# Optimization experiments

Hardware: AMD Instinct MI355X
Metric: run time of the kernel (lower is better)

Reference implementation:

```python
import functools
import jax, jax.numpy as jnp
from jax import lax
import numpy as np

D_MODEL = 2048
BATCH = 16
SEQ = 2048
DEPTH = 1
DEC_BATCH = 32
DEC_SEQ = 4
PAST_LEN = 16384
PAGE_SIZE = 128

ATT_HEADS = 8
KV_HEADS = 2
HEAD_DIM = 128
GROUP = ATT_HEADS // KV_HEADS
ROT_DIM = HEAD_DIM // 4
ROPE_THETA = 500000.0
IDX_HEADS = 16
IDX_DIM = 64
IDX_ROT_DIM = IDX_DIM // 4
IDX_SCALE = (IDX_HEADS ** -0.5) * (IDX_DIM ** -0.5)
TOPK_MAX = 256
Q_BLOCK = 128
SSM_WIDTH = 512
SSM_GROUP = 16
SSM_GROUPS = SSM_WIDTH // SSM_GROUP
SSM_STATE = 64
D_FF = 5504
CONV_W = 3
PLE_DIM = 256
EPS = 1e-6

ATT_Q_W = ATT_HEADS * HEAD_DIM
ATT_KV_W = KV_HEADS * HEAD_DIM
IDX_Q_W = IDX_HEADS * IDX_DIM
IN_SIZES = (ATT_Q_W, ATT_KV_W, ATT_KV_W, IDX_Q_W, IDX_DIM, IDX_HEADS, SSM_WIDTH, D_MODEL, D_MODEL)
IN_SPLITS = tuple(int(s) for s in np.cumsum(IN_SIZES)[:-1])
IN_WIDTH = int(sum(IN_SIZES))


F32 = jnp.float32


def rmsnorm(x, g):
    xf = x.astype(F32)
    y = xf * lax.rsqrt(jnp.mean(xf * xf, axis=-1, keepdims=True) + EPS)
    return (y * g.astype(F32)).astype(x.dtype)


def partial_rope(x, pos, rot_dim):
    half = rot_dim // 2
    inv_freq = ROPE_THETA ** (-jnp.arange(half, dtype=F32) / half)
    ang = pos.astype(F32)[:, None] * inv_freq[None, :]
    cos = jnp.cos(ang)[:, None, :]
    sin = jnp.sin(ang)[:, None, :]
    xr = x[..., :rot_dim].astype(F32)
    x1, x2 = xr[..., :half], xr[..., half:]
    rot = jnp.concatenate([x1 * cos - x2 * sin, x2 * cos + x1 * sin], axis=-1).astype(x.dtype)
    return jnp.concatenate([rot, x[..., rot_dim:]], axis=-1)


def indexer_scores(iq, iw, ik):
    qk = jnp.einsum('bthd,bsd->bths', iq, ik, preferred_element_type=F32)
    return jnp.einsum('bth,bths->bts', iw.astype(F32), jax.nn.relu(qk))


def sparse_attend(q, k_sel, v_sel, valid):
    B, T = q.shape[0], q.shape[1]
    qg = q.reshape(B, T, KV_HEADS, GROUP, HEAD_DIM)
    s = jnp.einsum('btgrd,btkgd->btgrk', qg, k_sel, preferred_element_type=F32) * (HEAD_DIM ** -0.5)
    s = jnp.where(valid[:, :, None, None, :], s, -jnp.inf)
    p = jax.nn.softmax(s, axis=-1)
    o = jnp.einsum('btgrk,btkgd->btgrd', p.astype(v_sel.dtype), v_sel)
    return o.reshape(B, T, ATT_Q_W)


def gather_rows(src, idx):
    return jax.vmap(lambda s, i: s[i])(src, idx)


def prompt_sparse_attention(q, k, v, iq, ik, iw):
    B, T = q.shape[0], q.shape[1]
    topk = min(TOPK_MAX, T // 4)
    n_blk = T // Q_BLOCK
    key_pos = jnp.arange(T)

    def block(i):
        t0 = i * Q_BLOCK
        qb = lax.dynamic_slice_in_dim(q, t0, Q_BLOCK, axis=1)
        iqb = lax.dynamic_slice_in_dim(iq, t0, Q_BLOCK, axis=1)
        iwb = lax.dynamic_slice_in_dim(iw, t0, Q_BLOCK, axis=1)
        qpos = t0 + jnp.arange(Q_BLOCK)
        sc = indexer_scores(iqb, iwb, ik)
        sc = jnp.where((key_pos[None, :] <= qpos[:, None])[None], sc, -jnp.inf)
        _, idx = lax.top_k(sc, topk)
        valid = idx <= qpos[None, :, None]
        return sparse_attend(qb, gather_rows(k, idx), gather_rows(v, idx), valid)

    out = lax.map(block, jnp.arange(n_blk))
    return jnp.transpose(out, (1, 0, 2, 3)).reshape(B, T, ATT_Q_W)


def sample_sparse_attention(q, k, v, iq, ik, iw, cache_k, cache_v, cache_ik, page_table):
    B, T = q.shape[0], q.shape[1]
    past = page_table.shape[1] * PAGE_SIZE
    L = past + T
    topk = min(TOPK_MAX, L // 4)
    ik_past = cache_ik[page_table].reshape(B, past, IDX_DIM)
    ik_all = jnp.concatenate([ik_past, ik.astype(ik_past.dtype)], axis=1)
    qpos = past + jnp.arange(T)
    key_pos = jnp.arange(L)
    sc = indexer_scores(iq, iw, ik_all)
    sc = jnp.where((key_pos[None, :] <= qpos[:, None])[None], sc, -jnp.inf)
    _, idx = lax.top_k(sc, topk)
    valid = idx <= qpos[None, :, None]
    in_past = idx < past
    pidx = jnp.minimum(idx, past - 1)
    phys = jnp.take_along_axis(page_table, (pidx // PAGE_SIZE).reshape(B, -1), axis=1).reshape(pidx.shape)
    rows = phys * PAGE_SIZE + pidx % PAGE_SIZE
    flat_k = cache_k.reshape(-1, KV_HEADS, HEAD_DIM)
    flat_v = cache_v.reshape(-1, KV_HEADS, HEAD_DIM)
    nidx = jnp.clip(idx - past, 0, T - 1)
    sel = in_past[..., None, None]
    k_sel = jnp.where(sel, flat_k[rows], gather_rows(k, nidx).astype(flat_k.dtype))
    v_sel = jnp.where(sel, flat_v[rows], gather_rows(v, nidx).astype(flat_v.dtype))
    return sparse_attend(q.astype(k_sel.dtype), k_sel, v_sel, valid).astype(q.dtype)


def complex_affine_combine(e1, e2):
    a1r, a1i, b1r, b1i = e1
    a2r, a2i, b2r, b2i = e2
    ar = a2r * a1r - a2i * a1i
    ai = a2r * a1i + a2i * a1r
    br = a2r * b1r - a2i * b1i + b2r
    bi = a2r * b1i + a2i * b1r + b2i
    return (ar, ai, br, bi)


def s5_branch(u, s0_re, s0_im, lw):
    B, T = u.shape[0], u.shape[1]
    ug = u.reshape(B, T, SSM_GROUPS, SSM_GROUP).astype(F32)
    a_re = lw['ssm_a_re'].astype(F32)
    a_im = lw['ssm_a_im'].astype(F32)
    dt = jnp.exp(lw['ssm_log_dt'].astype(F32))[:, None]
    mag = jnp.exp(a_re * dt)
    ang = a_im * dt
    ab_re, ab_im = mag * jnp.cos(ang), mag * jnp.sin(ang)
    den = a_re * a_re + a_im * a_im
    f_re = ((ab_re - 1.0) * a_re + ab_im * a_im) / den
    f_im = (ab_im * a_re - (ab_re - 1.0) * a_im) / den
    b_re = lw['ssm_b_re'].astype(F32)
    b_im = lw['ssm_b_im'].astype(F32)
    bb_re = f_re[..., None] * b_re - f_im[..., None] * b_im
    bb_im = f_re[..., None] * b_im + f_im[..., None] * b_re
    bu_re = jnp.einsum('btgc,gnc->btgn', ug, bb_re)
    bu_im = jnp.einsum('btgc,gnc->btgn', ug, bb_im)
    a_seq_re = jnp.broadcast_to(ab_re[None, None], (1, T, SSM_GROUPS, SSM_STATE))
    a_seq_im = jnp.broadcast_to(ab_im[None, None], (1, T, SSM_GROUPS, SSM_STATE))
    acum_re, acum_im, s_re, s_im = lax.associative_scan(
        complex_affine_combine, (a_seq_re, a_seq_im, bu_re, bu_im), axis=1)
    x0r = s0_re.astype(F32)[:, None]
    x0i = s0_im.astype(F32)[:, None]
    s_re = s_re + acum_re * x0r - acum_im * x0i
    s_im = s_im + acum_re * x0i + acum_im * x0r
    y = (jnp.einsum('btgn,gcn->btgc', s_re, lw['ssm_c_re'].astype(F32))
         - jnp.einsum('btgn,gcn->btgc', s_im, lw['ssm_c_im'].astype(F32))
         + ug * lw['ssm_d'].astype(F32).reshape(SSM_GROUPS, SSM_GROUP))
    y = y.reshape(B, T, SSM_WIDTH).astype(u.dtype)
    z = jax.nn.gelu(y, approximate=True)
    z = z * jax.nn.sigmoid(z @ lw['w_glu'])
    return z, s_re[:, -1], s_im[:, -1]


def conv_ffn(h, conv0, lw):
    T = h.shape[1]
    up = h @ lw['w_up']
    ext = jnp.concatenate([conv0.astype(up.dtype), up], axis=1)
    cw = lw['conv_w']
    c = sum(ext[:, j:j + T] * cw[j] for j in range(CONV_W)) + lw['conv_b']
    gate, val = jnp.split(c, 2, axis=-1)
    out = (jax.nn.gelu(gate, approximate=True) * val) @ lw['w_down']
    return out, ext[:, -(CONV_W - 1):]


def decoder_layer(x, p, pos, attend, s0_re, s0_im, conv0, lw):
    B, T, _ = x.shape
    h = rmsnorm(x, lw['g_mix'])
    proj = h @ lw['w_in']
    q, k, v, iq, ik, iw, u, ga, gs = jnp.split(proj, IN_SPLITS, axis=-1)
    q = partial_rope(rmsnorm(q.reshape(B, T, ATT_HEADS, HEAD_DIM), lw['g_q']), pos, ROT_DIM)
    k = partial_rope(rmsnorm(k.reshape(B, T, KV_HEADS, HEAD_DIM), lw['g_k']), pos, ROT_DIM)
    v = v.reshape(B, T, KV_HEADS, HEAD_DIM)
    iq = partial_rope(iq.reshape(B, T, IDX_HEADS, IDX_DIM), pos, IDX_ROT_DIM)
    ik = partial_rope(ik.reshape(B, T, 1, IDX_DIM), pos, IDX_ROT_DIM).reshape(B, T, IDX_DIM)
    iw = iw * IDX_SCALE
    o_att = attend(q, k, v, iq, ik, iw)
    z, s_re, s_im = s5_branch(u, s0_re, s0_im, lw)
    merged = (jax.nn.sigmoid(ga) * (o_att @ lw['w_att_br'])
              + jax.nn.sigmoid(gs) * (z @ lw['w_ssm_br']))
    x = x + merged @ lw['w_o']
    f, conv_new = conv_ffn(rmsnorm(x, lw['g_ffn']), conv0, lw)
    x = x + f
    ple = rmsnorm(p @ lw['w_ple'], lw['g_ple'])
    x = x + jax.nn.sigmoid(rmsnorm(x, lw['g_pg']) @ lw['w_pg']) * ple
    return x, k, v, ik, s_re, s_im, conv_new


def setup_inputs(seed: int = 0) -> dict:
    key = jax.random.key(seed)
    ks = iter(jax.random.split(key, 48))

    def nrm(shape, scale):
        return jax.random.normal(next(ks), shape, F32) * scale

    n_pages = PAST_LEN // PAGE_SIZE
    n_pool = (DEC_BATCH * n_pages * 5) // 4
    page_table = jax.random.permutation(next(ks), n_pool)[:DEC_BATCH * n_pages]
    page_table = page_table.reshape(DEC_BATCH, n_pages).astype(jnp.int32)
    log_dt = jax.random.uniform(next(ks), (DEPTH, SSM_GROUPS), F32, float(np.log(1e-3)), float(np.log(1e-1)))
    a_im = jnp.pi * jnp.arange(SSM_STATE, dtype=F32)[None, None, :] + nrm((DEPTH, SSM_GROUPS, SSM_STATE), 0.01)
    return {
        'x_prompt': nrm((BATCH, SEQ, D_MODEL), 1.0),
        'x_sample': nrm((DEC_BATCH, DEC_SEQ, D_MODEL), 1.0),
        'cache_k': nrm((DEPTH, n_pool, PAGE_SIZE, KV_HEADS, HEAD_DIM), 1.0),
        'cache_v': nrm((DEPTH, n_pool, PAGE_SIZE, KV_HEADS, HEAD_DIM), 1.0),
        'cache_idx_k': nrm((DEPTH, n_pool, PAGE_SIZE, IDX_DIM), 1.0),
        'state_ssm_re': nrm((DEPTH, DEC_BATCH, SSM_GROUPS, SSM_STATE), 0.1),
        'state_ssm_im': nrm((DEPTH, DEC_BATCH, SSM_GROUPS, SSM_STATE), 0.1),
        'state_conv': nrm((DEPTH, DEC_BATCH, CONV_W - 1, 2 * D_FF), 0.5),
        'page_table': page_table,
# ... rest of the reference not shown
```

## Files before the change

### kernel.hip

```cpp
#include <hip/hip_runtime.h>
#include <cstdio>
#include <cstdint>

#define LAS __attribute__((address_space(3)))
#define GAS __attribute__((address_space(1)))
typedef unsigned short bf16_t;
typedef short bf16x8 __attribute__((ext_vector_type(8)));
typedef short bf16x4 __attribute__((ext_vector_type(4)));
typedef float f32x4 __attribute__((ext_vector_type(4)));
typedef float f32x2 __attribute__((ext_vector_type(2)));
typedef float f32x16 __attribute__((ext_vector_type(16)));
typedef unsigned u32x4 __attribute__((ext_vector_type(4)));
typedef unsigned u32x2 __attribute__((ext_vector_type(2)));
typedef unsigned long long u64;

constexpr int DM = 2048, NB = 16, SEQ = 2048, DB = 32, DT = 4, PAST = 16384, PAGE = 128, NPG = 128;
constexpr int TP = NB * SEQ, TS = DB * DT, MR = TP + TS, MP = 33024;
constexpr int NH = 8, NKV = 2, HD = 128, IH = 16, IDD = 64;
constexpr int SSMW = 512, SG = 32, SN = 64;
constexpr int DFF = 5504, DFF2 = 11008, PLE = 256;
constexpr int INW = 7248, INWP = 7424;
constexpr int C_Q = 0, C_K = 1024, C_V = 1280, C_IQ = 1536, C_IK = 2560, C_IW = 2624, C_U = 2640, C_GA = 3152, C_GS = 5200;
constexpr float EPS = 1e-6f, IDX_SCALE = 0.03125f;
constexpr int SSM_L = 32, SSM_NCH = SEQ / SSM_L;
// ... 215 lines not shown
#undef PG8_LDA
#undef PG8_LDB
#undef PG8_MMA
#undef PG8_WAIT_V
#undef PG8_WAIT_L
#undef PG8_BAR
#undef PG8_SCHED
}
}
#define EPI_ROWS_BEGIN  _Pragma("unroll") for (int ai = 0; ai < 2; ++ai) _Pragma("unroll") for (int m = 0; m < 4; ++m) { const int row = u.pm * 256 + ai * 128 + wr * 64 + m * 16 + fr;
#define EPI_ROWS_END    }
__device__ __forceinline__ u32x4 pack8(const f32x4 a, const f32x4 b) { u32x4 w; w.x = cvt_pk_bf16(a[0], a[1]); w.y = cvt_pk_bf16(a[2], a[3]); w.z = cvt_pk_bf16(b[0], b[1]); w.w = cvt_pk_bf16(b[2], b[3]); return w; }
__device__ __forceinline__ void unpack8(const u32x4 w, f32x4& a, f32x4& b) { a = (f32x4){bf_lo(w.x), bf_hi(w.x), bf_lo(w.y), bf_hi(w.y)}; b = (f32x4){bf_lo(w.z), bf_hi(w.z), bf_lo(w.w), bf_hi(w.w)}; }
__device__ __forceinline__ f32x4 sig4(const f32x4 x) { return (f32x4){sigmoidf_(x[0]), sigmoidf_(x[1]), sigmoidf_(x[2]), sigmoidf_(x[3])}; }

struct EpiStoreBf16 {
    static constexpr bool PERM = true, AFTER_DRAIN = false;
    bf16_t* O; int ldc;
    __device__ __forceinline__ void operator()(const f32x4 (&acc)[2][2][4][2], const pg8::Unit& u, int wr, int wc, int fr, int fq) const {
        const int col0 = u.pn * 256 + wc * 32 + 8 * fq;
        EPI_ROWS_BEGIN
            bf16_t* rowp = O + (size_t)row * ldc + col0;
#pragma unroll
            for (int bj = 0; bj < 2; ++bj) *(u32x4*)(rowp + bj * 128) = pack8(acc[ai][bj][m][0], acc[ai][bj][m][1]);
        EPI_ROWS_END
    }
};
struct EpiGlu {
    static constexpr bool PERM = true, AFTER_DRAIN = false;
    const bf16_t* Z; bf16_t* O; int ldc;
    __device__ __forceinline__ void operator()(const f32x4 (&acc)[2][2][4][2], const pg8::Unit& u, int wr, int wc, int fr, int fq) const {
        const int col0 = u.pn * 256 + wc * 32 + 8 * fq;
        EPI_ROWS_BEGIN
#pragma unroll
            for (int bj = 0; bj < 2; ++bj) { const size_t o = (size_t)row * ldc + col0 + bj * 128; f32x4 z0, z1; unpack8(*(const u32x4*)(Z + o), z0, z1);
                *(u32x4*)(O + o) = pack8(z0 * sig4(acc[ai][bj][m][0]), z1 * sig4(acc[ai][bj][m][1])); }
        EPI_ROWS_END
    }
};
template <bool ADD> struct EpiGate {
    static constexpr bool PERM = true, AFTER_DRAIN = false;
    const bf16_t* Gt; int ldg; bf16_t* O; int ldc;
    __device__ __forceinline__ void operator()(const f32x4 (&acc)[2][2][4][2], const pg8::Unit& u, int wr, int wc, int fr, int fq) const {
        const int col0 = u.pn * 256 + wc * 32 + 8 * fq;
        EPI_ROWS_BEGIN
#pragma unroll
            for (int bj = 0; bj < 2; ++bj) { f32x4 g0, g1; unpack8(*(const u32x4*)(Gt + (size_t)row * ldg + col0 + bj * 128), g0, g1);
                f32x4 r0 = sig4(g0) * acc[ai][bj][m][0], r1 = sig4(g1) * acc[ai][bj][m][1]; bf16_t* op = O + (size_t)row * ldc + col0 + bj * 128;
                if (ADD) { f32x4 o0, o1; unpack8(*(const u32x4*)op, o0, o1); r0 += o0; r1 += o1; }
                *(u32x4*)op = pack8(r0, r1); }
        EPI_ROWS_END
    }
};
struct EpiResid {
    static constexpr bool PERM = false, AFTER_DRAIN = false;
    const float* bp; const float* bs; float* out;
    __device__ __forceinline__ void operator()(const f32x4 (&acc)[2][2][4][2], const pg8::Unit& u, int wr, int wc, int fr, int fq) const {
        const int col0 = u.pn * 256 + wc * 32 + 4 * fq;
        EPI_ROWS_BEGIN
            if (row < MR) { const float* b = (row < TP ? bp + (size_t)row * DM : bs + (size_t)(row - TP) * DM) + col0; float* o = out + (size_t)row * DM + col0;
#pragma unroll
                for (int bj = 0; bj < 2; ++bj)
#pragma unroll
                    for (int n = 0; n < 2; ++n) *(f32x4*)(o + bj * 128 + n * 16) = *(const f32x4*)(b + bj * 128 + n * 16) + acc[ai][bj][m][n]; }
        EPI_ROWS_END
    }
};
struct EpiPg {
    static constexpr bool PERM = false, AFTER_DRAIN = false;
    float* out; const bf16_t* pr; const float* rsp; const float* gp;
    __device__ __forceinline__ void operator()(const f32x4 (&acc)[2][2][4][2], const pg8::Unit& u, int wr, int wc, int fr, int fq) const {
        const int col0 = u.pn * 256 + wc * 32 + 4 * fq;
        f32x4 gv[2][2];
#pragma unroll
        for (int bj = 0; bj < 2; ++bj)
#pragma unroll
            for (int n = 0; n < 2; ++n) gv[bj][n] = *(const f32x4*)(gp + col0 + bj * 128 + n * 16);
        EPI_ROWS_BEGIN
            if (row < MR) { const float rs = rsp[row]; float* o = out + (size_t)row * DM + col0; const bf16_t* p = pr + (size_t)row * DM + col0;
#pragma unroll
                for (int bj = 0; bj < 2; ++bj)
#pragma unroll
                    for (int n = 0; n < 2; ++n) { const u32x2 w = *(const u32x2*)(p + bj * 128 + n * 16); const f32x4 pv = (f32x4){bf_lo(w.x), bf_hi(w.x), bf_lo(w.y), bf_hi(w.y)};
                        *(f32x4*)(o + bj * 128 + n * 16) = *(const f32x4*)(o + bj * 128 + n * 16) + sig4(acc[ai][bj][m][n]) * pv * gv[bj][n] * rs; } }
        EPI_ROWS_END
    }
};
#define XB_TMO      128
#define XB_XCNT(j)  (256  + 64 * (j))
#define XB_XSUB(j)  (1280 + 64 * (j))
#define XB_XGEN(j)  (2304 + 64 * (j))
#define XB_TOP      3328
#define XB_TOPGEN   3392
#define XCD_BAR_WORDS 3456
#define XB_SPIN_CAP (1u << 18)

__device__ __forceinline__ unsigned xb_ld(unsigned* p)              { return __hip_atomic_load(p, __ATOMIC_RELAXED, __HIP_MEMORY_SCOPE_AGENT); }
__device__ __forceinline__ unsigned xb_add(unsigned* p, unsigned v) { return __hip_atomic_fetch_add(p, v, __ATOMIC_RELAXED, __HIP_MEMORY_SCOPE_AGENT); }
__device__ __forceinline__ unsigned xb_xcc_id() { return (unsigned)__builtin_amdgcn_s_getreg((3 << 11) | 20) & 0xFu; }
// ... 50 lines not shown
            asm volatile("s_waitcnt vmcnt(0)" ::: "memory");
        }
    }
    __syncthreads();
}
__device__ __forceinline__ void cexp_d(double re, double im, int k, double& ore, double& oim) {
    const double sc = 1.0 / (double)(1ull << k); const double zr = re * sc, zi = im * sc;
    double tr = 1.0, ti = 0.0, sr = 1.0, si = 0.0;
#pragma unroll 1
    for (int n = 1; n <= 12; ++n) { const double inv = 1.0 / (double)n; const double nr = (tr * zr - ti * zi) * inv, ni = (tr * zi + ti * zr) * inv; tr = nr; ti = ni; sr += tr; si += ti; }
#pragma unroll 1
    for (int i = 0; i < k; ++i) { const double nr = sr * sr - si * si, ni = 2.0 * sr * si; sr = nr; si = ni; }
    ore = sr; oim = si;
}

__device__ __forceinline__ void transpose_item(const float* __restrict__ W, int K, int N, bf16_t* __restrict__ WT, int nblk, LAS float* scr, int item, int lane) {
    const int kb = item / nblk, nb = item % nblk, k0 = 64 * kb, n0 = 32 * nb;
    const int nn = n0 + (lane & 31); const bool ok = nn < N;
#pragma unroll 8
    for (int i = 0; i < 32; ++i) { const int kk = 2 * i + (lane >> 5); scr[kk * 33 + (lane & 31)] = ok ? W[(size_t)(k0 + kk) * N + nn] : 0.f; }
    LDS_WAIT(); asm volatile("" ::: "memory");
    const int c = lane & 7;
#pragma unroll
    for (int j = 0; j < 4; ++j) { const int n = (lane >> 3) + 8 * j; const LAS float* s = scr + (8 * c) * 33 + n;
        u32x4 o; o.x = cvt_pk_bf16(s[0 * 33], s[1 * 33]); o.y = cvt_pk_bf16(s[2 * 33], s[3 * 33]); o.z = cvt_pk_bf16(s[4 * 33], s[5 * 33]); o.w = cvt_pk_bf16(s[6 * 33], s[7 * 33]);
        *(u32x4*)(WT + (size_t)(n0 + n) * K + k0 + 8 * c) = o; }
    LDS_WAIT(); asm volatile("" ::: "memory");
}
__device__ __forceinline__ void rms_row_to_bf16(const float* __restrict__ xrow, const float* __restrict__ g, bf16_t* __restrict__ orow, int lane) {
    const f32x4* xr = (const f32x4*)xrow + lane; const f32x4* gr = (const f32x4*)g + lane;
    f32x4 v[8]; float s = 0.f;
#pragma unroll
    for (int j = 0; j < 8; ++j) { v[j] = xr[64 * j]; s += (v[j].x * v[j].x + v[j].y * v[j].y) + (v[j].z * v[j].z + v[j].w * v[j].w); }
    const float rstd = 1.0f / sqrtf(wave_sum(s) * (1.f / DM) + EPS);
    u32x2* o8 = (u32x2*)orow + lane;
#pragma unroll
    for (int j = 0; j < 8; ++j) { const f32x4 gg = gr[64 * j]; u32x2 w; w.x = cvt_pk_bf16(v[j].x * rstd * gg.x, v[j].y * rstd * gg.y); w.y = cvt_pk_bf16(v[j].z * rstd * gg.z, v[j].w * rstd * gg.w); o8[64 * j] = w; }
}
__device__ __forceinline__ void ld16bf(const bf16_t* p, float (&v)[16]) {
    const u32x4 a = *(const u32x4*)p, b = *(const u32x4*)(p + 8);
    v[0] = bf_lo(a.x); v[1] = bf_hi(a.x); v[2] = bf_lo(a.y); v[3] = bf_hi(a.y); v[4] = bf_lo(a.z); v[5] = bf_hi(a.z); v[6] = bf_lo(a.w); v[7] = bf_hi(a.w);
    v[8] = bf_lo(b.x); v[9] = bf_hi(b.x); v[10] = bf_lo(b.y); v[11] = bf_hi(b.y); v[12] = bf_lo(b.z); v[13] = bf_hi(b.z); v[14] = bf_lo(b.w); v[15] = bf_hi(b.w);
}
__device__ __forceinline__ void st16bf(bf16_t* p, const float (&v)[16]) {
    u32x4 a, b; a.x = cvt_pk_bf16(v[0], v[1]); a.y = cvt_pk_bf16(v[2], v[3]); a.z = cvt_pk_bf16(v[4], v[5]); a.w = cvt_pk_bf16(v[6], v[7]);
    b.x = cvt_pk_bf16(v[8], v[9]); b.y = cvt_pk_bf16(v[10], v[11]); b.z = cvt_pk_bf16(v[12], v[13]); b.w = cvt_pk_bf16(v[14], v[15]);
    *(u32x4*)p = a; *(u32x4*)(p + 8) = b;
}
__device__ __forceinline__ void st16f(float* p, const float (&v)[16]) {
#pragma unroll
    for (int j = 0; j < 4; ++j) *(f32x4*)(p + 4 * j) = (f32x4){v[4 * j], v[4 * j + 1], v[4 * j + 2], v[4 * j + 3]};
}
// ... 496 lines not shown
#pragma unroll 2
    for (int r = 0; r < nrows; ++r) {
        float gc[8], vc[8], a[8];
        ld8bf(up + (row0 + r) * DFF2 + col, gc); ld8bf(up + (row0 + r) * DFF2 + DFF + col, vc);
#pragma unroll
        for (int e = 0; e < 8; ++e) { const float cgt = wg[0][e] * g2[e] + wg[1][e] * g1[e] + wg[2][e] * gc[e] + bg[e]; const float cvl = wv[0][e] * v2[e] + wv[1][e] * v1[e] + wv[2][e] * vc[e] + bv[e]; a[e] = gelu_tanh(cgt) * cvl; }
        u32x4 w; w.x = cvt_pk_bf16(a[0], a[1]); w.y = cvt_pk_bf16(a[2], a[3]); w.z = cvt_pk_bf16(a[4], a[5]); w.w = cvt_pk_bf16(a[6], a[7]);
        *(u32x4*)(act + (row0 + r) * DFF + col) = w;
        const int t = tbase + r;
        if (!samp && t >= SEQ - 2) { float* o = out + O_CVP + ((size_t)b * 2 + (t - (SEQ - 2))) * DFF2; st8f(o + col, gc); st8f(o + DFF + col, vc); }
        if (samp && t >= DT - 2) { float* o = out + O_CVS + ((size_t)b * 2 + (t - (DT - 2))) * DFF2; st8f(o + col, gc); st8f(o + DFF + col, vc); }
#pragma unroll
        for (int e = 0; e < 8; ++e) { g2[e] = g1[e]; g1[e] = gc[e]; v2[e] = v1[e]; v1[e] = vc[e]; }
    }
}
constexpr int NPH = 15;
#ifndef MK_N_LAUNCHES
#define MK_N_LAUNCHES 1
#endif
struct Args { const void* in[36]; float* out; unsigned char* ws; int ph_lo, ph_hi, bar_region, pad; };

__global__ void __launch_bounds__(NWAVES * 64, 2) fwd(Args args) {
    extern __shared__ __attribute__((aligned(16))) unsigned char lds_raw[];
    LAS unsigned char* lds = (LAS unsigned char*)lds_raw;
    const int tid = threadIdx.x, lane = tid & 63, wave = __builtin_amdgcn_readfirstlane(tid >> 6);
    const int G = gridDim.x; const int bx = blockIdx.x; const int vcu = (G % 8 == 0) ? (bx % 8) * (G / 8) + bx / 8 : bx;
    const int gw = vcu * NWAVES + wave, NGW = G * NWAVES;
    unsigned char* ws = args.ws; float* out = args.out;
    const float* x_p = (const float*)args.in[0]; const float* x_s = (const float*)args.in[1];
    const float* cache_k = (const float*)args.in[2]; const float* cache_v = (const float*)args.in[3]; const float* cache_ik = (const float*)args.in[4];
    const float* st_re = (const float*)args.in[5]; const float* st_im = (const float*)args.in[6]; const float* st_conv = (const float*)args.in[7];
    const int* ptab = (const int*)args.in[8]; const float* p_p = (const float*)args.in[9]; const float* p_s = (const float*)args.in[10];
    const float* g_mix = (const float*)args.in[11]; const float* w_in = (const float*)args.in[12]; const float* g_q = (const float*)args.in[13]; const float* g_k = (const float*)args.in[14];
    const float* a_re = (const float*)args.in[15]; const float* a_im = (const float*)args.in[16]; const float* log_dt = (const float*)args.in[17];
    const float* sb_re = (const float*)args.in[18]; const float* sb_im = (const float*)args.in[19]; const float* sc_re = (const float*)args.in[20]; const float* sc_im = (const float*)args.in[21];
    const float* ssm_d = (const float*)args.in[22]; const float* w_glu = (const float*)args.in[23]; const float* w_att = (const float*)args.in[24]; const float* w_ssm = (const float*)args.in[25];
    const float* w_o = (const float*)args.in[26]; const float* g_ffn = (const float*)args.in[27]; const float* w_up = (const float*)args.in[28]; const float* conv_w = (const float*)args.in[29];
    const float* conv_b = (const float*)args.in[30]; const float* w_down = (const float*)args.in[31]; const float* w_ple = (const float*)args.in[32]; const float* g_ple = (const float*)args.in[33];
    const float* g_pg = (const float*)args.in[34]; const float* w_pg = (const float*)args.in[35];
    float* RT = (float*)(ws + WS_RT); unsigned char* SSC = ws + WS_SSC;
    bf16_t* WIN = (bf16_t*)(ws + WS_WIN); bf16_t* WGLU = (bf16_t*)(ws + WS_WGLU); bf16_t* WATT = (bf16_t*)(ws + WS_WATT); bf16_t* WSSM = (bf16_t*)(ws + WS_WSSM); bf16_t* WO = (bf16_t*)(ws + WS_WO);
    bf16_t* WUP = (bf16_t*)(ws + WS_WUP); bf16_t* WDN = (bf16_t*)(ws + WS_WDN); bf16_t* WPLE = (bf16_t*)(ws + WS_WPLE); bf16_t* WPG = (bf16_t*)(ws + WS_WPG);
    bf16_t* H = (bf16_t*)(ws + WS_H); bf16_t* PBF = (bf16_t*)(ws + WS_PBF); bf16_t* PLER = (bf16_t*)(ws + WS_PLER); float* RSP = (float*)(ws + WS_RSP);
    bf16_t* PROJ = (bf16_t*)(ws + WS_PROJ); bf16_t* QN = (bf16_t*)(ws + WS_QN); bf16_t* KN = (bf16_t*)(ws + WS_KN); bf16_t* VB = (bf16_t*)(ws + WS_VB); bf16_t* IQ = (bf16_t*)(ws + WS_IQ);
    bf16_t* IKR = (bf16_t*)(ws + WS_IKR); float* IW = (float*)(ws + WS_IW); float* SC = (float*)(ws + WS_SC); float* SSC2 = (float*)(ws + WS_SSC2); u64* BMK = (u64*)(ws + WS_BM); int* SIDX = (int*)(ws + WS_SIDX);
    bf16_t* OATT = (bf16_t*)(ws + WS_OATT); bf16_t* Z = (bf16_t*)(ws + WS_Z); bf16_t* Z2 = (bf16_t*)(ws + WS_Z2); f32x2* SE = (f32x2*)(ws + WS_SE); f32x2* SIN = (f32x2*)(ws + WS_SIN);
    bf16_t* MRG = (bf16_t*)(ws + WS_MRG); bf16_t* UP = (bf16_t*)(ws + WS_UP); bf16_t* ACT = (bf16_t*)(ws + WS_ACT);

    for (int u = tid; u < (LDS_BYTES - LDSCTL_OFF) / 4; u += NWAVES * 64) ((LAS unsigned*)(lds + LDSCTL_OFF))[u] = 0u;
    __syncthreads();
    const int lo = args.ph_lo, hi = args.ph_hi;
    XcdBarrier bar; bar.bar = (unsigned*)(ws + WS_CTL) + CW_BAR + args.bar_region * XCD_BAR_WORDS; bar.x = 0; bar.st = nullptr;
    if (hi - lo > 1) bar = xcd_barrier_post((unsigned*)(ws + WS_CTL) + CW_BAR + args.bar_region * XCD_BAR_WORDS, (volatile LAS unsigned*)(lds + MISC_OFF) + 8);
#define IN(k) (lo <= (k) && (k) < hi)
#define SEAM(k) do { if (IN(k) && IN((k) + 1)) xcd_barrier(bar); } while (0)
#define XROW(m) ((m) < TP ? x_p + (size_t)(m) * DM : x_s + (size_t)((m) - TP) * DM)
    const SsmConst sscn{(const float*)(SSC + SSC_ABAR), (const float*)(SSC + SSC_A32), (const bf16_t*)(SSC + SSC_BBT), (const bf16_t*)(SSC + SSC_CMT)};

    if (IN(0)) {
        LAS float* scr = (LAS float*)(lds + wave * 16384);
        constexpr int I0 = (DM / 64) * (INWP / 32), I1 = (512 / 64) * (512 / 32), I2 = (1024 / 64) * (DM / 32), I3 = (512 / 64) * (DM / 32), I4 = (DM / 64) * (DM / 32),
                      I5 = (DM / 64) * (DFF2 / 32), I6 = (DFF / 64) * (DM / 32), I7 = (PLE / 64) * (DM / 32), I8 = (DM / 64) * (DM / 32);
        constexpr int NITEMS = I0 + I1 + I2 + I3 + I4 + I5 + I6 + I7 + I8;
        for (int it = gw; it < NITEMS; it += NGW) {
            int r = it;
            if (r < I0) { transpose_item(w_in, DM, INW, WIN, INWP / 32, scr, r, lane); continue; } r -= I0;
            if (r < I1) { transpose_item(w_glu, 512, 512, WGLU, 512 / 32, scr, r, lane); continue; } r -= I1;
            if (r < I2) { transpose_item(w_att, 1024, DM, WATT, DM / 32, scr, r, lane); continue; } r -= I2;
            if (r < I3) { transpose_item(w_ssm, 512, DM, WSSM, DM / 32, scr, r, lane); continue; } r -= I3;
            if (r < I4) { transpose_item(w_o, DM, DM, WO, DM / 32, scr, r, lane); continue; } r -= I4;
            if (r < I5) { transpose_item(w_up, DM, DFF2, WUP, DFF2 / 32, scr, r, lane); continue; } r -= I5;
            if (r < I6) { transpose_item(w_down, DFF, DM, WDN, DM / 32, scr, r, lane); continue; } r -= I6;
            if (r < I7) { transpose_item(w_ple, PLE, DM, WPLE, DM / 32, scr, r, lane); continue; } r -= I7;
            transpose_item(w_pg, DM, DM, WPG, DM / 32, scr, r, lane);
        }
        for (int m = gw; m < MR; m += NGW) {
            rms_row_to_bf16(XROW(m), g_mix, H + (size_t)m * DM, lane);
            const float* pr = m < TP ? p_p + (size_t)m * PLE : p_s + (size_t)(m - TP) * PLE;
            const f32x4 v = *((const f32x4*)pr + lane); u32x2 w; w.x = cvt_pk_bf16(v.x, v.y); w.y = cvt_pk_bf16(v.z, v.w); *((u32x2*)(PBF + (size_t)m * PLE) + lane) = w;
        }
        for (int e = gw * 64 + lane; e < (SEQ + DT) * 24; e += NGW * 64) {
            const int pi = e / 24, i = e % 24; const double pos = pi < SEQ ? (double)pi : (double)(PAST + pi - SEQ);
            const double ex = i < 16 ? (double)i / 16.0 : (double)(i - 16) / 8.0; double inv, dum; cexp_d(-ex * 13.122363377404328, 0.0, 10, inv, dum);
            double c, s; cexp_d(0.0, pos * inv, 20, c, s);
            if (i < 16) { RT[pi * 48 + i] = (float)c; RT[pi * 48 + 16 + i] = (float)s; } else { RT[pi * 48 + 32 + (i - 16)] = (float)c; RT[pi * 48 + 40 + (i - 16)] = (float)s; }
        }
        for (int gn = gw * 64 + lane; gn < SG * SN; gn += NGW * 64) ssm_constants(gn, a_re, a_im, log_dt, sb_re, sb_im, sc_re, sc_im, SSC);
    }
    SEAM(0);
    if (IN(1)) {
        { pg8::Gemm g{H, WIN, MP, INWP, DM, DM}; pg8::StaticOrder S; S.init(MP, INWP, G, bx); EpiStoreBf16 E{PROJ, INWP};
          pg8::gemm_phase<EpiStoreBf16, pg8::StaticOrder, true, true>(lds, g, S, E); }
        { pg8::Gemm g{PBF, WPLE, MP, DM, PLE, PLE}; pg8::StaticOrder S; S.init(MP, DM, G, bx); EpiStoreBf16 E{PLER, DM};
          pg8::gemm_phase<EpiStoreBf16, pg8::StaticOrder, true, true>(lds, g, S, E); }
    }
    SEAM(1);
    if (IN(2)) {
        for (int task = gw; task < SSM_NCH * SG; task += NGW) ssm_task<0>(0, task & 31, task >> 5, lane, sscn, PROJ, ssm_d, SE, SIN, nullptr, nullptr, Z, nullptr, nullptr);
        for (int row = gw; row < MR; row += NGW) ta_row(row, lane, PROJ, RT, g_q, g_k, QN, KN, VB, IQ, IKR, IW, out);
    }
    SEAM(2);
    if (IN(3)) {
        for (int u = vcu; u < 256; u += G) { const int b = u >> 4, y = u & 15; idx_prompt_block(b, y, wave, lane, IQ, IKR, IW, SC); idx_prompt_block(b, 31 - y, wave, lane, IQ, IKR, IW, SC); }
        for (int u = vcu; u < 512; u += G) idx_sample_unit(u >> 4, u & 15, wave, lane, IQ, IKR, IW, cache_ik, ptab, SSC2);
        for (int idx = gw * 64 + lane; idx < NB * SG * SN; idx += NGW * 64) ssm_carry(idx, sscn.a32, SE, SIN, out + O_SRP, out + O_SIP);
    }
    SEAM(3);
    if (IN(4)) {
        for (int r = vcu; r < TS; r += G) select_sample_row(r, tid, lane, wave, SSC2, SIDX, (LAS unsigned*)lds);
        for (int k = gw; k < TP; k += NGW) { const int b = k >> 11, t0 = k & (SEQ - 1); const int t = (b & 1) ? (SEQ - 1 - t0) : t0; select_prompt_row(__builtin_amdgcn_readfirstlane(b * SEQ + t), lane, SC, BMK); }
        for (int task = gw; task < SSM_NCH * SG + 2 * SG; task += NGW) {
            if (task < SSM_NCH * SG) ssm_task<1>(0, task & 31, task >> 5, lane, sscn, PROJ, ssm_d, SE, SIN, nullptr, nullptr, Z, nullptr, nullptr);
            else { const int k = task - SSM_NCH * SG; ssm_task<2>(k >> 5, k & 31, 0, lane, sscn, PROJ, ssm_d, SE, SIN, st_re, st_im, Z, out + O_SRS, out + O_SIS); }
        }
    }
    SEAM(4);
    if (IN(5)) {
        {
            const int total = NB * NH * 4;
            auto mkref = [&](int L, int pass) { const int gq = L & 3, y = (L >> 2) & 3, kvh = (L >> 4) & 1, b = L >> 5; const int h = kvh * 4 + gq, qb = pass ? 7 - y : y;
                att::BlockRef r; const size_t q0 = ((size_t)b * SEQ + (size_t)qb * 256) * 1024 + h * 128;
                r.Q = QN + q0; r.O = OATT + q0; r.K = KN + (size_t)b * SEQ * 256 + kvh * 128; r.V = VB + (size_t)b * SEQ * 256 + kvh * 128; r.MB = BMK + ((size_t)b * SEQ + (size_t)qb * 256) * 32; r.P0 = qb * 256; return r; };
            int L = vcu;
            if (L < total) {
                int pass = 0; att::BlockRef cur = mkref(L, 0); att::Seam S;
                att::attn_prime(cur, (char*)lds_raw, S);
                for (;;) {
                    const bool more_pass = pass == 0, more_item = L + G < total, last = !more_pass && !more_item;
                    int passn = pass + 1, Ln = L; if (!more_pass) { passn = 0; Ln = more_item ? L + G : L; }
                    const att::BlockRef nxt = last ? cur : mkref(Ln, passn);
                    att::attn_block(cur, nxt, (char*)lds_raw, S);
                    if (last) break;
                    cur = nxt; pass = passn; L = Ln;
                }
            }
            VM_WAIT(); __syncthreads();
        }
        for (int u = vcu; u < 256; u += G) sample_attn_unit(u, tid, lane, wave, lds, QN, SIDX, ptab, cache_k, cache_v, out, OATT);
        { pg8::Gemm g{Z, WGLU, MP, 512, 512, 512}; pg8::StaticOrder S; S.init(MP, 512, G, bx); EpiGlu E{Z, Z2, 512};
          pg8::gemm_phase<EpiGlu, pg8::StaticOrder, true, true>(lds, g, S, E); }
    }
    SEAM(5);
    if (IN(6)) { pg8::Gemm g{OATT, WATT, MP, DM, 1024, 1024}; pg8::StaticOrder S; S.init(MP, DM, G, bx); EpiGate<false> E{PROJ + C_GA, INWP, MRG, DM};
        pg8::gemm_phase<EpiGate<false>, pg8::StaticOrder, true, true>(lds, g, S, E); }
    SEAM(6);
    if (IN(7)) { pg8::Gemm g{Z2, WSSM, MP, DM, 512, 512}; pg8::StaticOrder S; S.init(MP, DM, G, bx); EpiGate<true> E{PROJ + C_GS, INWP, MRG, DM};
        pg8::gemm_phase<EpiGate<true>, pg8::StaticOrder, true, true>(lds, g, S, E); }
    SEAM(7);
    if (IN(8)) { pg8::Gemm g{MRG, WO, MP, DM, DM, DM}; pg8::StaticOrder S; S.init(MP, DM, G, bx); EpiResid E{x_p, x_s, out + O_Y};
        pg8::gemm_phase<EpiResid, pg8::StaticOrder, true, true>(lds, g, S, E); }
    SEAM(8);
    if (IN(9)) { for (int m = gw; m < MR; m += NGW) rms_row_to_bf16(out + O_Y + (size_t)m * DM, g_ffn, H + (size_t)m * DM, lane); }
    SEAM(9);
    if (IN(10)) { pg8::Gemm g{H, WUP, MP, DFF2, DM, DM}; pg8::StaticOrder S; S.init(MP, DFF2, G, bx); EpiStoreBf16 E{UP, DFF2};
        pg8::gemm_phase<EpiStoreBf16, pg8::StaticOrder, true, true>(lds, g, S, E); }
    SEAM(10);
    if (IN(11)) { for (int it = gw; it < (512 + DB) * 11; it += NGW) conv_item(it / 11, it % 11, lane, UP, ACT, conv_w, conv_b, st_conv, out); }
    SEAM(11);
    if (IN(12)) { pg8::Gemm g{ACT, WDN, MP, DM, DFF, DFF}; pg8::StaticOrder S; S.init(MP, DM, G, bx); EpiResid E{out + O_Y, out + O_Y + (size_t)TP * DM, out + O_Y};
        pg8::gemm_phase<EpiResid, pg8::StaticOrder, true, true>(lds, g, S, E); }
    SEAM(12);
    if (IN(13)) { for (int m = gw; m < MR; m += NGW) { rms_row_to_bf16(out + O_Y + (size_t)m * DM, g_pg, H + (size_t)m * DM, lane);
            const bf16_t* pr = PLER + (size_t)m * DM + 32 * lane; float ss = 0.f;
#pragma unroll
            for (int j = 0; j < 4; ++j) { f32x4 a, b; unpack8(*(const u32x4*)(pr + 8 * j), a, b); ss += (a[0] * a[0] + a[1] * a[1]) + (a[2] * a[2] + a[3] * a[3]) + (b[0] * b[0] + b[1] * b[1]) + (b[2] * b[2] + b[3] * b[3]); }
            ss = wave_sum(ss); if (lane == 0) RSP[m] = 1.0f / sqrtf(ss * (1.f / DM) + EPS); } }
    SEAM(13);
    if (IN(14)) { pg8::Gemm g{H, WPG, MP, DM, DM, DM}; pg8::StaticOrder S; S.init(MP, DM, G, bx); EpiPg E{out + O_Y, PLER, RSP, g_ple};
        pg8::gemm_phase<EpiPg, pg8::StaticOrder, true, true>(lds, g, S, E); }
#undef IN
#undef SEAM
#undef XROW
}

extern "C" void kernel_launch(void* const* d_in, const int* in_sizes, int n_in, void* d_out, int out_size, void* d_ws, size_t ws_size, hipStream_t stream) {
    static int grid = 0;
    if (grid == 0) {
        if (n_in != 36 || out_size != (int)O_END || ws_size < WS_END) { fprintf(stderr, "kernel_launch: unexpected shapes (n_in %d, out %d, ws %zu; want 36, %zu, >= %zu)\n", n_in, out_size, ws_size, (size_t)O_END, (size_t)WS_END); grid = -1; return; }
        int dev = 0, cus = 0, per_cu = 0;
        if (hipGetDevice(&dev) != hipSuccess || hipDeviceGetAttribute(&cus, hipDeviceAttributeMultiprocessorCount, dev) != hipSuccess) { grid = -1; return; }
        if (hipFuncSetAttribute((const void*)fwd, hipFuncAttributeMaxDynamicSharedMemorySize, LDS_BYTES) != hipSuccess) { fprintf(stderr, "kernel_launch: hipFuncSetAttribute failed\n"); grid = -1; return; }
        if (hipOccupancyMaxActiveBlocksPerMultiprocessor(&per_cu, (const void*)fwd, NWAVES * 64, LDS_BYTES) != hipSuccess || per_cu < 1) fprintf(stderr, "kernel_launch: occupancy query reports %d\n", per_cu);
        (void)hipGetLastError();
// ... 14 lines not shown
```

Before: 5.551 ms.

## Fold RMSNorm gains into weights and fuse norms into GEMM epilogues

Folds the RMSNorm gain vectors into the transposed w_in, w_up and w_pg weights. The per-row inverse RMS is now applied in the GEMM epilogues, and the row sums of squares are gathered with atomics inside the residual and PLE epilogues. This removes the two standalone row-normalization phases and their grid-wide seams. The residual stream is also kept in bf16 in the H buffer instead of fp32 in the output, which cuts memory traffic but lowers residual precision. A per-phase repeat table is added for experiments and defaults to one pass.

```diff
diff --git a/kernel.hip b/kernel.hip
--- a/kernel.hip
+++ b/kernel.hip
@@ -253,15 +253,20 @@
 __device__ __forceinline__ void unpack8(const u32x4 w, f32x4& a, f32x4& b) { a = (f32x4){bf_lo(w.x), bf_hi(w.x), bf_lo(w.y), bf_hi(w.y)}; b = (f32x4){bf_lo(w.z), bf_hi(w.z), bf_lo(w.w), bf_hi(w.w)}; }
 __device__ __forceinline__ f32x4 sig4(const f32x4 x) { return (f32x4){sigmoidf_(x[0]), sigmoidf_(x[1]), sigmoidf_(x[2]), sigmoidf_(x[3])}; }
 
-struct EpiStoreBf16 {
+__device__ __forceinline__ void ssq_add(float* ssq, int row, float part, int fq) { part += __shfl_xor(part, 16); part += __shfl_xor(part, 32); if (fq == 0) atomicAdd(ssq + row, part); }
+__device__ __forceinline__ float sq4(const f32x4 a) { return (a[0] * a[0] + a[1] * a[1]) + (a[2] * a[2] + a[3] * a[3]); }
+template <int RS, bool SSQ> struct EpiStoreBf16 {
     static constexpr bool PERM = true, AFTER_DRAIN = false;
-    bf16_t* O; int ldc;
+    bf16_t* O; int ldc; const float* rs; float* ssq;
     __device__ __forceinline__ void operator()(const f32x4 (&acc)[2][2][4][2], const pg8::Unit& u, int wr, int wc, int fr, int fq) const {
         const int col0 = u.pn * 256 + wc * 32 + 8 * fq;
         EPI_ROWS_BEGIN
             bf16_t* rowp = O + (size_t)row * ldc + col0;
-#pragma unroll
-            for (int bj = 0; bj < 2; ++bj) *(u32x4*)(rowp + bj * 128) = pack8(acc[ai][bj][m][0], acc[ai][bj][m][1]);
+            float sc = 1.f; if (RS == 1) sc = rs[row]; if (RS == 2) sc = 1.0f / sqrtf(rs[row] * (1.f / DM) + EPS);
+            float part = 0.f;
+#pragma unroll
+            for (int bj = 0; bj < 2; ++bj) { const f32x4 v0 = acc[ai][bj][m][0] * sc, v1 = acc[ai][bj][m][1] * sc; if (SSQ) part += sq4(v0) + sq4(v1); *(u32x4*)(rowp + bj * 128) = pack8(v0, v1); }
+            if (SSQ) ssq_add(ssq, row, part, fq);
         EPI_ROWS_END
     }
 };
@@ -291,23 +296,22 @@
         EPI_ROWS_END
     }
 };
-struct EpiResid {
-    static constexpr bool PERM = false, AFTER_DRAIN = false;
-    const float* bp; const float* bs; float* out;
+struct EpiResidBf {
+    static constexpr bool PERM = true, AFTER_DRAIN = false;
+    bf16_t* X; float* ssq;
     __device__ __forceinline__ void operator()(const f32x4 (&acc)[2][2][4][2], const pg8::Unit& u, int wr, int wc, int fr, int fq) const {
-        const int col0 = u.pn * 256 + wc * 32 + 4 * fq;
+        const int col0 = u.pn * 256 + wc * 32 + 8 * fq;
         EPI_ROWS_BEGIN
-            if (row < MR) { const float* b = (row < TP ? bp + (size_t)row * DM : bs + (size_t)(row - TP) * DM) + col0; float* o = out + (size_t)row * DM + col0;
-#pragma unroll
-                for (int bj = 0; bj < 2; ++bj)
-#pragma unroll
-                    for (int n = 0; n < 2; ++n) *(f32x4*)(o + bj * 128 + n * 16) = *(const f32x4*)(b + bj * 128 + n * 16) + acc[ai][bj][m][n]; }
+            bf16_t* rowp = X + (size_t)row * DM + col0; float part = 0.f;
+#pragma unroll
+            for (int bj = 0; bj < 2; ++bj) { f32x4 x0, x1; unpack8(*(const u32x4*)(rowp + bj * 128), x0, x1); x0 += acc[ai][bj][m][0]; x1 += acc[ai][bj][m][1]; part += sq4(x0) + sq4(x1); *(u32x4*)(rowp + bj * 128) = pack8(x0, x1); }
+            ssq_add(ssq, row, part, fq);
         EPI_ROWS_END
     }
 };
 struct EpiPg {
     static constexpr bool PERM = false, AFTER_DRAIN = false;
-    float* out; const bf16_t* pr; const float* rsp; const float* gp;
+    float* out; const bf16_t* x2; const bf16_t* pr; const float* ssq2; const float* ssqp; const float* gp;
     __device__ __forceinline__ void operator()(const f32x4 (&acc)[2][2][4][2], const pg8::Unit& u, int wr, int wc, int fr, int fq) const {
         const int col0 = u.pn * 256 + wc * 32 + 4 * fq;
         f32x4 gv[2][2];
@@ -316,12 +320,14 @@
 #pragma unroll
             for (int n = 0; n < 2; ++n) gv[bj][n] = *(const f32x4*)(gp + col0 + bj * 128 + n * 16);
         EPI_ROWS_BEGIN
-            if (row < MR) { const float rs = rsp[row]; float* o = out + (size_t)row * DM + col0; const bf16_t* p = pr + (size_t)row * DM + col0;
+            if (row < MR) { const float r2 = 1.0f / sqrtf(ssq2[row] * (1.f / DM) + EPS), rp = 1.0f / sqrtf(ssqp[row] * (1.f / DM) + EPS);
+                float* o = out + (size_t)row * DM + col0; const bf16_t* p = pr + (size_t)row * DM + col0; const bf16_t* xx = x2 + (size_t)row * DM + col0;
 #pragma unroll
                 for (int bj = 0; bj < 2; ++bj)
 #pragma unroll
                     for (int n = 0; n < 2; ++n) { const u32x2 w = *(const u32x2*)(p + bj * 128 + n * 16); const f32x4 pv = (f32x4){bf_lo(w.x), bf_hi(w.x), bf_lo(w.y), bf_hi(w.y)};
-                        *(f32x4*)(o + bj * 128 + n * 16) = *(const f32x4*)(o + bj * 128 + n * 16) + sig4(acc[ai][bj][m][n]) * pv * gv[bj][n] * rs; } }
+                        const u32x2 xw = *(const u32x2*)(xx + bj * 128 + n * 16); const f32x4 xv = (f32x4){bf_lo(xw.x), bf_hi(xw.x), bf_lo(xw.y), bf_hi(xw.y)};
+                        *(f32x4*)(o + bj * 128 + n * 16) = xv + sig4(acc[ai][bj][m][n] * r2) * pv * gv[bj][n] * rp; } }
         EPI_ROWS_END
     }
 };
@@ -402,11 +408,11 @@
     ore = sr; oim = si;
 }
 
-__device__ __forceinline__ void transpose_item(const float* __restrict__ W, int K, int N, bf16_t* __restrict__ WT, int nblk, LAS float* scr, int item, int lane) {
+__device__ __forceinline__ void transpose_item(const float* __restrict__ W, int K, int N, bf16_t* __restrict__ WT, int nblk, LAS float* scr, int item, int lane, const float* __restrict__ gk = nullptr) {
     const int kb = item / nblk, nb = item % nblk, k0 = 64 * kb, n0 = 32 * nb;
     const int nn = n0 + (lane & 31); const bool ok = nn < N;
 #pragma unroll 8
-    for (int i = 0; i < 32; ++i) { const int kk = 2 * i + (lane >> 5); scr[kk * 33 + (lane & 31)] = ok ? W[(size_t)(k0 + kk) * N + nn] : 0.f; }
+    for (int i = 0; i < 32; ++i) { const int kk = 2 * i + (lane >> 5); float w = ok ? W[(size_t)(k0 + kk) * N + nn] : 0.f; if (gk) w *= gk[k0 + kk]; scr[kk * 33 + (lane & 31)] = w; }
     LDS_WAIT(); asm volatile("" ::: "memory");
     const int c = lane & 7;
 #pragma unroll
@@ -415,15 +421,16 @@
         *(u32x4*)(WT + (size_t)(n0 + n) * K + k0 + 8 * c) = o; }
     LDS_WAIT(); asm volatile("" ::: "memory");
 }
-__device__ __forceinline__ void rms_row_to_bf16(const float* __restrict__ xrow, const float* __restrict__ g, bf16_t* __restrict__ orow, int lane) {
-    const f32x4* xr = (const f32x4*)xrow + lane; const f32x4* gr = (const f32x4*)g + lane;
+__device__ __forceinline__ void row_to_bf16_rstd(const float* __restrict__ xrow, bf16_t* __restrict__ orow, float* __restrict__ rs, int lane) {
+    const f32x4* xr = (const f32x4*)xrow + lane;
     f32x4 v[8]; float s = 0.f;
 #pragma unroll
     for (int j = 0; j < 8; ++j) { v[j] = xr[64 * j]; s += (v[j].x * v[j].x + v[j].y * v[j].y) + (v[j].z * v[j].z + v[j].w * v[j].w); }
-    const float rstd = 1.0f / sqrtf(wave_sum(s) * (1.f / DM) + EPS);
+    s = wave_sum(s);
     u32x2* o8 = (u32x2*)orow + lane;
 #pragma unroll
-    for (int j = 0; j < 8; ++j) { const f32x4 gg = gr[64 * j]; u32x2 w; w.x = cvt_pk_bf16(v[j].x * rstd * gg.x, v[j].y * rstd * gg.y); w.y = cvt_pk_bf16(v[j].z * rstd * gg.z, v[j].w * rstd * gg.w); o8[64 * j] = w; }
+    for (int j = 0; j < 8; ++j) { u32x2 w; w.x = cvt_pk_bf16(v[j].x, v[j].y); w.y = cvt_pk_bf16(v[j].z, v[j].w); o8[64 * j] = w; }
+    if (lane == 0) *rs = 1.0f / sqrtf(s * (1.f / DM) + EPS);
 }
 __device__ __forceinline__ void ld16bf(const bf16_t* p, float (&v)[16]) {
     const u32x4 a = *(const u32x4*)p, b = *(const u32x4*)(p + 8);
@@ -950,7 +957,11 @@
         for (int e = 0; e < 8; ++e) { g2[e] = g1[e]; g1[e] = gc[e]; v2[e] = v1[e]; v1[e] = vc[e]; }
     }
 }
-constexpr int NPH = 15;
+constexpr int NPH = 13;
+#ifndef MK_REP
+#define MK_REP {1,1,1,1,1,1,1,1,1,1,1,1,1}
+#endif
+__device__ constexpr int kRep[NPH] = MK_REP;
 #ifndef MK_N_LAUNCHES
 #define MK_N_LAUNCHES 1
 #endif
@@ -977,7 +988,7 @@
     float* RT = (float*)(ws + WS_RT); unsigned char* SSC = ws + WS_SSC;
     bf16_t* WIN = (bf16_t*)(ws + WS_WIN); bf16_t* WGLU = (bf16_t*)(ws + WS_WGLU); bf16_t* WATT = (bf16_t*)(ws + WS_WATT); bf16_t* WSSM = (bf16_t*)(ws + WS_WSSM); bf16_t* WO = (bf16_t*)(ws + WS_WO);
     bf16_t* WUP = (bf16_t*)(ws + WS_WUP); bf16_t* WDN = (bf16_t*)(ws + WS_WDN); bf16_t* WPLE = (bf16_t*)(ws + WS_WPLE); bf16_t* WPG = (bf16_t*)(ws + WS_WPG);
-    bf16_t* H = (bf16_t*)(ws + WS_H); bf16_t* PBF = (bf16_t*)(ws + WS_PBF); bf16_t* PLER = (bf16_t*)(ws + WS_PLER); float* RSP = (float*)(ws + WS_RSP);
+    bf16_t* H = (bf16_t*)(ws + WS_H); bf16_t* PBF = (bf16_t*)(ws + WS_PBF); bf16_t* PLER = (bf16_t*)(ws + WS_PLER); float* RS0 = (float*)(ws + WS_RSP); float* SSQ1 = (float*)(ws + WS_RSP + 262144); float* SSQ2 = (float*)(ws + WS_RSP + 524288); float* SSQP = (float*)(ws + WS_RSP + 786432);
     bf16_t* PROJ = (bf16_t*)(ws + WS_PROJ); bf16_t* QN = (bf16_t*)(ws + WS_QN); bf16_t* KN = (bf16_t*)(ws + WS_KN); bf16_t* VB = (bf16_t*)(ws + WS_VB); bf16_t* IQ = (bf16_t*)(ws + WS_IQ);
     bf16_t* IKR = (bf16_t*)(ws + WS_IKR); float* IW = (float*)(ws + WS_IW); float* SC = (float*)(ws + WS_SC); float* SSC2 = (float*)(ws + WS_SSC2); u64* BMK = (u64*)(ws + WS_BM); int* SIDX = (int*)(ws + WS_SIDX);
     bf16_t* OATT = (bf16_t*)(ws + WS_OATT); bf16_t* Z = (bf16_t*)(ws + WS_Z); bf16_t* Z2 = (bf16_t*)(ws + WS_Z2); f32x2* SE = (f32x2*)(ws + WS_SE); f32x2* SIN = (f32x2*)(ws + WS_SIN);
@@ -993,25 +1004,25 @@
 #define XROW(m) ((m) < TP ? x_p + (size_t)(m) * DM : x_s + (size_t)((m) - TP) * DM)
     const SsmConst sscn{(const float*)(SSC + SSC_ABAR), (const float*)(SSC + SSC_A32), (const bf16_t*)(SSC + SSC_BBT), (const bf16_t*)(SSC + SSC_CMT)};
 
-    if (IN(0)) {
+    if (IN(0)) for (int rep_ = 0; rep_ < kRep[0]; ++rep_) {
         LAS float* scr = (LAS float*)(lds + wave * 16384);
         constexpr int I0 = (DM / 64) * (INWP / 32), I1 = (512 / 64) * (512 / 32), I2 = (1024 / 64) * (DM / 32), I3 = (512 / 64) * (DM / 32), I4 = (DM / 64) * (DM / 32),
                       I5 = (DM / 64) * (DFF2 / 32), I6 = (DFF / 64) * (DM / 32), I7 = (PLE / 64) * (DM / 32), I8 = (DM / 64) * (DM / 32);
         constexpr int NITEMS = I0 + I1 + I2 + I3 + I4 + I5 + I6 + I7 + I8;
         for (int it = gw; it < NITEMS; it += NGW) {
             int r = it;
-            if (r < I0) { transpose_item(w_in, DM, INW, WIN, INWP / 32, scr, r, lane); continue; } r -= I0;
+            if (r < I0) { transpose_item(w_in, DM, INW, WIN, INWP / 32, scr, r, lane, g_mix); continue; } r -= I0;
             if (r < I1) { transpose_item(w_glu, 512, 512, WGLU, 512 / 32, scr, r, lane); continue; } r -= I1;
             if (r < I2) { transpose_item(w_att, 1024, DM, WATT, DM / 32, scr, r, lane); continue; } r -= I2;
             if (r < I3) { transpose_item(w_ssm, 512, DM, WSSM, DM / 32, scr, r, lane); continue; } r -= I3;
             if (r < I4) { transpose_item(w_o, DM, DM, WO, DM / 32, scr, r, lane); continue; } r -= I4;
-            if (r < I5) { transpose_item(w_up, DM, DFF2, WUP, DFF2 / 32, scr, r, lane); continue; } r -= I5;
+            if (r < I5) { transpose_item(w_up, DM, DFF2, WUP, DFF2 / 32, scr, r, lane, g_ffn); continue; } r -= I5;
             if (r < I6) { transpose_item(w_down, DFF, DM, WDN, DM / 32, scr, r, lane); continue; } r -= I6;
             if (r < I7) { transpose_item(w_ple, PLE, DM, WPLE, DM / 32, scr, r, lane); continue; } r -= I7;
-            transpose_item(w_pg, DM, DM, WPG, DM / 32, scr, r, lane);
+            transpose_item(w_pg, DM, DM, WPG, DM / 32, scr, r, lane, g_pg);
         }
         for (int m = gw; m < MR; m += NGW) {
-            rms_row_to_bf16(XROW(m), g_mix, H + (size_t)m * DM, lane);
+            row_to_bf16_rstd(XROW(m), H + (size_t)m * DM, RS0 + m, lane);
             const float* pr = m < TP ? p_p + (size_t)m * PLE : p_s + (size_t)(m - TP) * PLE;
             const f32x4 v = *((const f32x4*)pr + lane); u32x2 w; w.x = cvt_pk_bf16(v.x, v.y); w.y = cvt_pk_bf16(v.z, v.w); *((u32x2*)(PBF + (size_t)m * PLE) + lane) = w;
         }
@@ -1021,28 +1032,29 @@
             double c, s; cexp_d(0.0, pos * inv, 20, c, s);
             if (i < 16) { RT[pi * 48 + i] = (float)c; RT[pi * 48 + 16 + i] = (float)s; } else { RT[pi * 48 + 32 + (i - 16)] = (float)c; RT[pi * 48 + 40 + (i - 16)] = (float)s; }
         }
+        for (int m = gw * 64 + lane; m < MP; m += NGW * 64) { SSQ1[m] = 0.f; SSQ2[m] = 0.f; SSQP[m] = 0.f; }
         for (int gn = gw * 64 + lane; gn < SG * SN; gn += NGW * 64) ssm_constants(gn, a_re, a_im, log_dt, sb_re, sb_im, sc_re, sc_im, SSC);
     }
     SEAM(0);
-    if (IN(1)) {
-        { pg8::Gemm g{H, WIN, MP, INWP, DM, DM}; pg8::StaticOrder S; S.init(MP, INWP, G, bx); EpiStoreBf16 E{PROJ, INWP};
-          pg8::gemm_phase<EpiStoreBf16, pg8::StaticOrder, true, true>(lds, g, S, E); }
-        { pg8::Gemm g{PBF, WPLE, MP, DM, PLE, PLE}; pg8::StaticOrder S; S.init(MP, DM, G, bx); EpiStoreBf16 E{PLER, DM};
-          pg8::gemm_phase<EpiStoreBf16, pg8::StaticOrder, true, true>(lds, g, S, E); }
+    if (IN(1)) for (int rep_ = 0; rep_ < kRep[1]; ++rep_) {
+        { pg8::Gemm g{H, WIN, MP, INWP, DM, DM}; pg8::StaticOrder S; S.init(MP, INWP, G, bx); EpiStoreBf16<1, false> E{PROJ, INWP, RS0, nullptr};
+          pg8::gemm_phase<EpiStoreBf16<1, false>, pg8::StaticOrder, true, true>(lds, g, S, E); }
+        { pg8::Gemm g{PBF, WPLE, MP, DM, PLE, PLE}; pg8::StaticOrder S; S.init(MP, DM, G, bx); EpiStoreBf16<0, true> E{PLER, DM, nullptr, SSQP};
+          pg8::gemm_phase<EpiStoreBf16<0, true>, pg8::StaticOrder, true, true>(lds, g, S, E); }
     }
     SEAM(1);
-    if (IN(2)) {
+    if (IN(2)) for (int rep_ = 0; rep_ < kRep[2]; ++rep_) {
         for (int task = gw; task < SSM_NCH * SG; task += NGW) ssm_task<0>(0, task & 31, task >> 5, lane, sscn, PROJ, ssm_d, SE, SIN, nullptr, nullptr, Z, nullptr, nullptr);
         for (int row = gw; row < MR; row += NGW) ta_row(row, lane, PROJ, RT, g_q, g_k, QN, KN, VB, IQ, IKR, IW, out);
     }
     SEAM(2);
-    if (IN(3)) {
+    if (IN(3)) for (int rep_ = 0; rep_ < kRep[3]; ++rep_) {
         for (int u = vcu; u < 256; u += G) { const int b = u >> 4, y = u & 15; idx_prompt_block(b, y, wave, lane, IQ, IKR, IW, SC); idx_prompt_block(b, 31 - y, wave, lane, IQ, IKR, IW, SC); }
         for (int u = vcu; u < 512; u += G) idx_sample_unit(u >> 4, u & 15, wave, lane, IQ, IKR, IW, cache_ik, ptab, SSC2);
         for (int idx = gw * 64 + lane; idx < NB * SG * SN; idx += NGW * 64) ssm_carry(idx, sscn.a32, SE, SIN, out + O_SRP, out + O_SIP);
     }
     SEAM(3);
-    if (IN(4)) {
+    if (IN(4)) for (int rep_ = 0; rep_ < kRep[4]; ++rep_) {
         for (int r = vcu; r < TS; r += G) select_sample_row(r, tid, lane, wave, SSC2, SIDX, (LAS unsigned*)lds);
         for (int k = gw; k < TP; k += NGW) { const int b = k >> 11, t0 = k & (SEQ - 1); const int t = (b & 1) ? (SEQ - 1 - t0) : t0; select_prompt_row(__builtin_amdgcn_readfirstlane(b * SEQ + t), lane, SC, BMK); }
         for (int task = gw; task < SSM_NCH * SG + 2 * SG; task += NGW) {
@@ -1051,7 +1063,7 @@
         }
     }
     SEAM(4);
-    if (IN(5)) {
+    if (IN(5)) for (int rep_ = 0; rep_ < kRep[5]; ++rep_) {
         {
             const int total = NB * NH * 4;
             auto mkref = [&](int L, int pass) { const int gq = L & 3, y = (L >> 2) & 3, kvh = (L >> 4) & 1, b = L >> 5; const int h = kvh * 4 + gq, qb = pass ? 7 - y : y;
@@ -1077,32 +1089,24 @@
           pg8::gemm_phase<EpiGlu, pg8::StaticOrder, true, true>(lds, g, S, E); }
     }
     SEAM(5);
-    if (IN(6)) { pg8::Gemm g{OATT, WATT, MP, DM, 1024, 1024}; pg8::StaticOrder S; S.init(MP, DM, G, bx); EpiGate<false> E{PROJ + C_GA, INWP, MRG, DM};
+    if (IN(6)) for (int rep_ = 0; rep_ < kRep[6]; ++rep_) { pg8::Gemm g{OATT, WATT, MP, DM, 1024, 1024}; pg8::StaticOrder S; S.init(MP, DM, G, bx); EpiGate<false> E{PROJ + C_GA, INWP, MRG, DM};
         pg8::gemm_phase<EpiGate<false>, pg8::StaticOrder, true, true>(lds, g, S, E); }
     SEAM(6);
     if (IN(7)) { pg8::Gemm g{Z2, WSSM, MP, DM, 512, 512}; pg8::StaticOrder S; S.init(MP, DM, G, bx); EpiGate<true> E{PROJ + C_GS, INWP, MRG, DM};
         pg8::gemm_phase<EpiGate<true>, pg8::StaticOrder, true, true>(lds, g, S, E); }
     SEAM(7);
-    if (IN(8)) { pg8::Gemm g{MRG, WO, MP, DM, DM, DM}; pg8::StaticOrder S; S.init(MP, DM, G, bx); EpiResid E{x_p, x_s, out + O_Y};
-        pg8::gemm_phase<EpiResid, pg8::StaticOrder, true, true>(lds, g, S, E); }
+    if (IN(8)) for (int rep_ = 0; rep_ < kRep[8]; ++rep_) { pg8::Gemm g{MRG, WO, MP, DM, DM, DM}; pg8::StaticOrder S; S.init(MP, DM, G, bx); EpiResidBf E{H, SSQ1};
+        pg8::gemm_phase<EpiResidBf, pg8::StaticOrder, true, true>(lds, g, S, E); }
     SEAM(8);
-    if (IN(9)) { for (int m = gw; m < MR; m += NGW) rms_row_to_bf16(out + O_Y + (size_t)m * DM, g_ffn, H + (size_t)m * DM, lane); }
+    if (IN(9)) for (int rep_ = 0; rep_ < kRep[9]; ++rep_) { pg8::Gemm g{H, WUP, MP, DFF2, DM, DM}; pg8::StaticOrder S; S.init(MP, DFF2, G, bx); EpiStoreBf16<2, false> E{UP, DFF2, SSQ1, nullptr};
+        pg8::gemm_phase<EpiStoreBf16<2, false>, pg8::StaticOrder, true, true>(lds, g, S, E); }
     SEAM(9);
-    if (IN(10)) { pg8::Gemm g{H, WUP, MP, DFF2, DM, DM}; pg8::StaticOrder S; S.init(MP, DFF2, G, bx); EpiStoreBf16 E{UP, DFF2};
-        pg8::gemm_phase<EpiStoreBf16, pg8::StaticOrder, true, true>(lds, g, S, E); }
+    if (IN(10)) for (int rep_ = 0; rep_ < kRep[10]; ++rep_) { for (int it = gw; it < (512 + DB) * 11; it += NGW) conv_item(it / 11, it % 11, lane, UP, ACT, conv_w, conv_b, st_conv, out); }
     SEAM(10);
-    if (IN(11)) { for (int it = gw; it < (512 + DB) * 11; it += NGW) conv_item(it / 11, it % 11, lane, UP, ACT, conv_w, conv_b, st_conv, out); }
+    if (IN(11)) { pg8::Gemm g{ACT, WDN, MP, DM, DFF, DFF}; pg8::StaticOrder S; S.init(MP, DM, G, bx); EpiResidBf E{H, SSQ2};
+        pg8::gemm_phase<EpiResidBf, pg8::StaticOrder, true, true>(lds, g, S, E); }
     SEAM(11);
-    if (IN(12)) { pg8::Gemm g{ACT, WDN, MP, DM, DFF, DFF}; pg8::StaticOrder S; S.init(MP, DM, G, bx); EpiResid E{out + O_Y, out + O_Y + (size_t)TP * DM, out + O_Y};
-        pg8::gemm_phase<EpiResid, pg8::StaticOrder, true, true>(lds, g, S, E); }
-    SEAM(12);
-    if (IN(13)) { for (int m = gw; m < MR; m += NGW) { rms_row_to_bf16(out + O_Y + (size_t)m * DM, g_pg, H + (size_t)m * DM, lane);
-            const bf16_t* pr = PLER + (size_t)m * DM + 32 * lane; float ss = 0.f;
-#pragma unroll
-            for (int j = 0; j < 4; ++j) { f32x4 a, b; unpack8(*(const u32x4*)(pr + 8 * j), a, b); ss += (a[0] * a[0] + a[1] * a[1]) + (a[2] * a[2] + a[3] * a[3]) + (b[0] * b[0] + b[1] * b[1]) + (b[2] * b[2] + b[3] * b[3]); }
-            ss = wave_sum(ss); if (lane == 0) RSP[m] = 1.0f / sqrtf(ss * (1.f / DM) + EPS); } }
-    SEAM(13);
-    if (IN(14)) { pg8::Gemm g{H, WPG, MP, DM, DM, DM}; pg8::StaticOrder S; S.init(MP, DM, G, bx); EpiPg E{out + O_Y, PLER, RSP, g_ple};
+    if (IN(12)) { pg8::Gemm g{H, WPG, MP, DM, DM, DM}; pg8::StaticOrder S; S.init(MP, DM, G, bx); EpiPg E{out + O_Y, H, PLER, SSQ2, SSQP, g_ple};
         pg8::gemm_phase<EpiPg, pg8::StaticOrder, true, true>(lds, g, S, E); }
 #undef IN
 #undef SEAM
```

Result: faster. 5.301 ms (-4.5%).
